# Optimization experiments

Hardware: AMD Instinct MI355X
Metric: run time of the kernel (lower is better)

## Reference

```python
"""Bidirectional hybrid encoder trunk: DEPTH pre-RMSNorm residual layers.

Each layer:
  xn = RMSNorm(x)
  [cq | ckv | k_rope | u | gate_logits] = xn @ W_in       (one combined input projection)
  branch A: multi-head latent attention (low-rank q / kv latents, decoupled shared rotary key,
            per-head QK RMS-norm, no mask) -> concat heads -> W_attn_up -> D_MODEL
  branch B: bidirectional S5 diagonal complex state-space layer (groups of 16 channels share a
            64-dim complex state, ZOH discretisation, associative scan forward and backward,
            y = Re(C_f s_f) + Re(C_b s_b) + D*u) -> GELU -> GLU to D_MODEL
  h = x + W_o( sigmoid(g_A) * A + sigmoid(g_B) * B )
  out = h + SwiGLU(RMSNorm(h))
Input  x: (BATCH, SEQ, D_MODEL) float32.  Output: (BATCH, SEQ, D_MODEL).
"""
import math
import jax
import jax.numpy as jnp
from jax import lax

D_MODEL = 1024
BATCH = 2
SEQ = 16384
DEPTH = 2

N_HEADS = 8
Q_LORA = 256
KV_LORA = 128
QK_NOPE = 64
QK_ROPE = 32
QK_DIM = QK_NOPE + QK_ROPE
V_DIM = 64
ATTN_WIDTH = N_HEADS * V_DIM
ROPE_THETA = 10000.0
Q_BLOCK = 128

D_SSM = 512
GROUP_CH = 16
N_GROUPS = D_SSM // GROUP_CH
STATE = 64
DT_MIN = 0.001
DT_MAX = 0.1

D_FF = ((8 * D_MODEL + 3 * 256 - 1) // (3 * 256)) * 256

IN_COLS = Q_LORA + KV_LORA + QK_ROPE + D_SSM + 2 * D_MODEL

EPS = 1e-6


def _rmsnorm(x, g):
    xf = x.astype(jnp.float32)
    y = xf * lax.rsqrt(jnp.mean(xf * xf, axis=-1, keepdims=True) + EPS)
    return (y * g.astype(jnp.float32)).astype(x.dtype)


def _rope(x, cos, sin):
    half = x.shape[-1] // 2
    x1, x2 = x[..., :half], x[..., half:]
    c = cos[None, :, None, :].astype(x.dtype)
    s = sin[None, :, None, :].astype(x.dtype)
    return jnp.concatenate([x1 * c - x2 * s, x2 * c + x1 * s], axis=-1)


def _mla(cq, ckv, k_rope, cos, sin, q_lat_g, w_uq, kv_lat_g, w_uk, w_uv, q_norm_g, k_norm_g):
    bsz, seq, _ = cq.shape
    cq = _rmsnorm(cq, q_lat_g)
    ckv = _rmsnorm(ckv, kv_lat_g)
    q = (cq @ w_uq).reshape(bsz, seq, N_HEADS, QK_DIM)
    k_nope = (ckv @ w_uk).reshape(bsz, seq, N_HEADS, QK_NOPE)
    v = (ckv @ w_uv).reshape(bsz, seq, N_HEADS, V_DIM)
    k_r = jnp.broadcast_to(k_rope[:, :, None, :], (bsz, seq, N_HEADS, QK_ROPE))
    k = jnp.concatenate([k_nope, k_r], axis=-1)
    q = _rmsnorm(q, q_norm_g)
    k = _rmsnorm(k, k_norm_g)
    q = jnp.concatenate([q[..., :QK_NOPE], _rope(q[..., QK_NOPE:], cos, sin)], axis=-1)
    k = jnp.concatenate([k[..., :QK_NOPE], _rope(k[..., QK_NOPE:], cos, sin)], axis=-1)
    scale = 1.0 / math.sqrt(QK_DIM)
    n_blk = seq // Q_BLOCK
    qb = q.reshape(bsz, n_blk, Q_BLOCK, N_HEADS, QK_DIM).transpose(1, 0, 2, 3, 4)

    def attend(qi):
        s = jnp.einsum('bqhd,bkhd->bhqk', qi, k, preferred_element_type=jnp.float32) * scale
        p = jax.nn.softmax(s, axis=-1)
        return jnp.einsum('bhqk,bkhv->bqhv', p.astype(v.dtype), v)

    o = lax.map(attend, qb)
    return o.transpose(1, 0, 2, 3, 4).reshape(bsz, seq, ATTN_WIDTH)


def _scan_combine(left, right):
    a1, b1 = left
    a2, b2 = right
    return a1 * a2, a2 * b1 + b2


def _s5_bidir(u, lam_re, lam_im, log_dt, b_re, b_im, c_re, c_im, d_skip):
    bsz, seq, _ = u.shape
    uf = u.astype(jnp.float32)
    ug = uf.reshape(bsz, seq, N_GROUPS, GROUP_CH).astype(jnp.complex64)
    y = d_skip.astype(jnp.float32) * uf
    for direction in range(2):
        lam = lax.complex(lam_re[direction].astype(jnp.float32), lam_im[direction].astype(jnp.float32))
        dt = jnp.exp(log_dt[direction].astype(jnp.float32))[:, None]
        lam_bar = jnp.exp(lam * dt)
        bmat = lax.complex(b_re[direction].astype(jnp.float32), b_im[direction].astype(jnp.float32))
        b_bar = ((lam_bar - 1.0) / lam)[..., None] * bmat
        bu = jnp.einsum('bsgc,gpc->bsgp', ug, b_bar)
        a = jnp.broadcast_to(lam_bar[None, None], (1, seq, N_GROUPS, STATE))
        _, states = lax.associative_scan(_scan_combine, (a, bu), reverse=(direction == 1), axis=1)
        cmat = lax.complex(c_re[direction].astype(jnp.float32), c_im[direction].astype(jnp.float32))
        y = y + jnp.real(jnp.einsum('bsgp,gcp->bsgc', states, cmat)).reshape(bsz, seq, D_SSM)
    return y.astype(u.dtype)


def _swiglu(x, w_gate, w_up, w_down):
    return (jax.nn.silu(x @ w_gate) * (x @ w_up)) @ w_down


def setup_inputs(seed: int = 0) -> dict:
    key = jax.random.key(seed)
    ks = jax.random.split(key, 32)

    def nrm(k, shape, fan_in):
        return jax.random.normal(k, shape, jnp.float32) * (fan_in ** -0.5)

    def gain(k, shape):
        return 1.0 + 0.02 * jax.random.normal(k, shape, jnp.float32)

    L = DEPTH
    n_idx = jnp.arange(STATE, dtype=jnp.float32)
    lam_re = -0.5 + 0.01 * jax.random.normal(ks[15], (L, 2, N_GROUPS, STATE), jnp.float32)
    lam_im = math.pi * n_idx + 0.01 * jax.random.normal(ks[16], (L, 2, N_GROUPS, STATE), jnp.float32)
    log_dt = jax.random.uniform(ks[17], (L, 2, N_GROUPS), jnp.float32,
                                minval=math.log(DT_MIN), maxval=math.log(DT_MAX))
    return {
        "x": jax.random.normal(ks[0], (BATCH, SEQ, D_MODEL), jnp.float32),
        "norm1_g": gain(ks[1], (L, D_MODEL)),
        "w_in": nrm(ks[2], (L, D_MODEL, IN_COLS), D_MODEL),
        "q_lat_g": gain(ks[3], (L, Q_LORA)),
        "w_uq": nrm(ks[4], (L, Q_LORA, N_HEADS * QK_DIM), Q_LORA),
        "kv_lat_g": gain(ks[5], (L, KV_LORA)),
        "w_uk": nrm(ks[6], (L, KV_LORA, N_HEADS * QK_NOPE), KV_LORA),
        "w_uv": nrm(ks[7], (L, KV_LORA, N_HEADS * V_DIM), KV_LORA),
        "q_norm_g": gain(ks[8], (L, QK_DIM)),
        "k_norm_g": gain(ks[9], (L, QK_DIM)),
        "w_attn_up": nrm(ks[10], (L, ATTN_WIDTH, D_MODEL), ATTN_WIDTH),
        "ssm_lam_re": lam_re,
        "ssm_lam_im": lam_im,
        "ssm_log_dt": log_dt,
        "ssm_b_re": nrm(ks[11], (L, 2, N_GROUPS, STATE, GROUP_CH), 2 * GROUP_CH),
        "ssm_b_im": nrm(ks[12], (L, 2, N_GROUPS, STATE, GROUP_CH), 2 * GROUP_CH),
        "ssm_c_re": nrm(ks[13], (L, 2, N_GROUPS, GROUP_CH, STATE), 2 * STATE),
        "ssm_c_im": nrm(ks[14], (L, 2, N_GROUPS, GROUP_CH, STATE), 2 * STATE),
        "ssm_d": jax.random.normal(ks[18], (L, D_SSM), jnp.float32),
        "w_glu": nrm(ks[19], (L, D_SSM, 2 * D_MODEL), D_SSM),
        "w_o": nrm(ks[20], (L, D_MODEL, D_MODEL), D_MODEL),
        "norm2_g": gain(ks[21], (L, D_MODEL)),
        "w_ffn_gate": nrm(ks[22], (L, D_MODEL, D_FF), D_MODEL),
        "w_ffn_up": nrm(ks[23], (L, D_MODEL, D_FF), D_MODEL),
        "w_ffn_down": nrm(ks[24], (L, D_FF, D_MODEL), D_FF),
    }


def reference(x, norm1_g, w_in, q_lat_g, w_uq, kv_lat_g, w_uk, w_uv, q_norm_g, k_norm_g,
              w_attn_up, ssm_lam_re, ssm_lam_im, ssm_log_dt, ssm_b_re, ssm_b_im, ssm_c_re,
              ssm_c_im, ssm_d, w_glu, w_o, norm2_g, w_ffn_gate, w_ffn_up, w_ffn_down):
    seq = x.shape[1]
    inv_freq = 1.0 / (ROPE_THETA ** (jnp.arange(0, QK_ROPE, 2, dtype=jnp.float32) / QK_ROPE))
    ang = jnp.arange(seq, dtype=jnp.float32)[:, None] * inv_freq[None, :]
    cos, sin = jnp.cos(ang), jnp.sin(ang)

    o1 = Q_LORA
    o2 = o1 + KV_LORA
    o3 = o2 + QK_ROPE
    o4 = o3 + D_SSM
    o5 = o4 + D_MODEL
    for l in range(DEPTH):
        xn = _rmsnorm(x, norm1_g[l])
        proj = xn @ w_in[l]
        cq, ckv, k_rope = proj[..., :o1], proj[..., o1:o2], proj[..., o2:o3]
        u = proj[..., o3:o4]
        gate_a = jax.nn.sigmoid(proj[..., o4:o5])
        gate_b = jax.nn.sigmoid(proj[..., o5:])

        attn = _mla(cq, ckv, k_rope, cos, sin, q_lat_g[l], w_uq[l], kv_lat_g[l], w_uk[l],
                    w_uv[l], q_norm_g[l], k_norm_g[l])
        branch_a = attn @ w_attn_up[l]

        y = _s5_bidir(u, ssm_lam_re[l], ssm_lam_im[l], ssm_log_dt[l], ssm_b_re[l], ssm_b_im[l],
                      ssm_c_re[l], ssm_c_im[l], ssm_d[l])
        z = jax.nn.gelu(y) @ w_glu[l]
        branch_b = z[..., :D_MODEL] * jax.nn.sigmoid(z[..., D_MODEL:])

        x = x + (gate_a * branch_a + gate_b * branch_b) @ w_o[l]
        x = x + _swiglu(_rmsnorm(x, norm2_g[l]), w_ffn_gate[l], w_ffn_up[l], w_ffn_down[l])
    return x
```

## Files before the change

kernel.hip:

```cpp
#include <hip/hip_runtime.h>
#include <hip/hip_cooperative_groups.h>
#include <cstdio>
#include <cstdint>
namespace cg = cooperative_groups;

#define LAS __attribute__((address_space(3)))
typedef unsigned short bf16_t;
typedef short bf16x8 __attribute__((ext_vector_type(8)));
typedef short s16x4 __attribute__((ext_vector_type(4)));
typedef float f32x4 __attribute__((ext_vector_type(4)));
typedef float f32x2 __attribute__((ext_vector_type(2)));
typedef float f32x16 __attribute__((ext_vector_type(16)));
typedef unsigned u32x4 __attribute__((ext_vector_type(4)));
typedef unsigned u32x2 __attribute__((ext_vector_type(2)));

constexpr int DM = 1024, BATCH = 2, SEQ = 16384, M = BATCH * SEQ, DEPTH = 2;
constexpr int NH = 8, QKD = 96, VD = 64;
constexpr int NG = 32, ST = 64;
constexpr int DFF = 2816;
constexpr int INC = 2976;
constexpr int PROJ_N = 3072;
constexpr int LDQ = 768, LDKV = 1280;
constexpr float EPS = 1e-6f;
constexpr int CHUNK = 512, NCH = SEQ / CHUNK;
// ... 6 lines not shown
constexpr size_t W_LAYER = 30 * MiB;
constexpr size_t W0 = 0, W1 = 6291456, W2 = 6684672, W3 = 7012352, W4 = 8585216, W5 = 10682368, W6 = 12779520, W7 = 24313856;
constexpr size_t WS_PROJ = 64 * MiB;
constexpr size_t WS_Q = 256 * MiB;
constexpr size_t WS_KV = 304 * MiB;
constexpr size_t WS_XN = 256 * MiB;
constexpr size_t WS_H = 256 * MiB;
constexpr size_t WS_YF = 384 * MiB;
constexpr size_t WS_MIX = 384 * MiB;
constexpr size_t WS_HN = 384 * MiB;
constexpr size_t WS_YG = 448 * MiB;
constexpr size_t WS_ATT = 480 * MiB;
constexpr size_t WS_END = 512 * MiB;
constexpr int LDS_BYTES = 131072 + 256;

struct Args { const float* in[25]; float* out; unsigned char* ws; int ph_lo, ph_hi; };

__device__ __forceinline__ unsigned cvt_pk_bf16(float lo, float hi) { unsigned r; asm("v_cvt_pk_bf16_f32 %0, %1, %2" : "=v"(r) : "v"(lo), "v"(hi)); return r; }
__device__ __forceinline__ float bf_lo(unsigned w) { return __uint_as_float(w << 16); }
__device__ __forceinline__ float bf_hi(unsigned w) { return __uint_as_float(w & 0xffff0000u); }
__device__ __forceinline__ float bf2f(bf16_t h) { return __uint_as_float(((unsigned)h) << 16); }
__device__ __forceinline__ bf16_t f2bf(float f) { return (bf16_t)(cvt_pk_bf16(f, 0.f) & 0xffffu); }
__device__ __forceinline__ float sigm(float x) { return __builtin_amdgcn_rcpf(1.f + __expf(-x)); }
__device__ __forceinline__ float wave_sum(float v) {
#pragma unroll
    for (int o = 1; o < 64; o <<= 1) v += __shfl_xor(v, o);
    return v;
}

namespace pg8 {
constexpr int BM = 256, BK = 64, HALF = 128, HTB = HALF * BK * 2, NXCD = 8, WGM = 8;
__host__ __device__ __forceinline__ int lds_byte(int r, int c) { const int st = (r >> 4) * 2 + (c >> 5), rr = r & 15, cc = c & 31, ob = rr * 64 + cc * 2; return st * 1024 + (ob ^ (((ob >> 9) & 1) << 5)); }
__host__ __device__ __forceinline__ void stage_rc(int b, int& R, int& C) { const int st = b / 1024, sb = b % 1024, swz = sb ^ (((sb >> 9) & 1) << 5); R = (st >> 1) * 16 + swz / 64; C = (st & 1) * 32 + (swz % 64) / 2; }
__host__ __device__ __forceinline__ int perm32(int rho) { const int n = rho >> 4, i = rho & 15; return 8 * (i >> 2) + 4 * n + (i & 3); }

struct Unit { int pm, pn; };
struct Gemm { const bf16_t* A; const bf16_t* Bt; int M, N, K, lda; };

struct StaticOrder {
    int nM, nN, nwg, G, c;
    __device__ void init(int M_, int N_, int G_, int c_) { nM = M_ / BM; nN = N_ / BM; nwg = nM * nN; G = G_; c = c_; }
    __device__ bool next(int i, Unit& u) const {
        const long L = (long)i * G + c; if (L >= nwg) return false;
        int wgid = (int)L; { const int q = nwg / NXCD, r = nwg % NXCD, xcd = wgid % NXCD, off = wgid / NXCD; wgid = (xcd < r ? xcd * (q + 1) : r * (q + 1) + (xcd - r) * q) + off; }
        const int nig = WGM * nN, gid = wgid / nig, fm = gid * WGM, gsz = (nM - fm) < WGM ? (nM - fm) : WGM;
        u.pm = fm + ((wgid % nig) % gsz); u.pn = (wgid % nig) / gsz; return true;
    }
};

typedef f32x4 Acc[2][2][4][2];

struct EpiBf {
    static constexpr bool PERM = true;
    bf16_t* O; int ldc; int sig_from;
    __device__ __forceinline__ void operator()(const Acc& acc, const Unit& u, int wr, int wc, int fr, int fq) const {
        const int row0 = u.pm * BM + wr * 64 + fr, col0 = u.pn * BM + wc * 32 + 8 * fq; const bool sg = u.pn >= sig_from;
#pragma unroll
        for (int ai = 0; ai < 2; ++ai)
#pragma unroll
            for (int m = 0; m < 4; ++m) { bf16_t* rowp = O + (size_t)(row0 + ai * HALF + m * 16) * ldc + col0;
#pragma unroll
                for (int bj = 0; bj < 2; ++bj) { f32x4 v0 = acc[ai][bj][m][0], v1 = acc[ai][bj][m][1];
                    if (sg) {
#pragma unroll
                        for (int i = 0; i < 4; ++i) { v0[i] = sigm(v0[i]); v1[i] = sigm(v1[i]); } }
                    u32x4 w; w.x = cvt_pk_bf16(v0[0], v0[1]); w.y = cvt_pk_bf16(v0[2], v0[3]); w.z = cvt_pk_bf16(v1[0], v1[1]); w.w = cvt_pk_bf16(v1[2], v1[3]);
                    *(u32x4*)(rowp + bj * HALF) = w; }
                asm volatile("" ::: "memory"); }
    }
};
template <int MODE> struct EpiPair {
    static constexpr bool PERM = true;
    bf16_t* O; int ldc; const bf16_t* gate; int ldg, goff;
    __device__ __forceinline__ void operator()(const Acc& acc, const Unit& u, int wr, int wc, int fr, int fq) const {
        const int row0 = u.pm * BM + wr * 64 + fr, j00 = u.pn * 128 + wc * 16 + 4 * fq;
#pragma unroll
        for (int ai = 0; ai < 2; ++ai)
#pragma unroll
            for (int m = 0; m < 4; ++m) { const size_t row = (size_t)(row0 + ai * HALF + m * 16);
#pragma unroll
                for (int bj = 0; bj < 2; ++bj) { const int j0 = j00 + bj * 64; const f32x4 a = acc[ai][bj][m][0], b = acc[ai][bj][m][1]; float o[4];
                    if (MODE == 0) { const u32x2 gw = *(const u32x2*)(gate + row * ldg + goff + j0);
                        const float g0 = bf_lo(gw.x), g1 = bf_hi(gw.x), g2 = bf_lo(gw.y), g3 = bf_hi(gw.y);
                        o[0] = g0 * a[0] * sigm(b[0]); o[1] = g1 * a[1] * sigm(b[1]); o[2] = g2 * a[2] * sigm(b[2]); o[3] = g3 * a[3] * sigm(b[3]);
                    } else {
#pragma unroll
                        for (int i = 0; i < 4; ++i) o[i] = a[i] * sigm(a[i]) * b[i]; }
                    u32x2 w; w.x = cvt_pk_bf16(o[0], o[1]); w.y = cvt_pk_bf16(o[2], o[3]);
                    *(u32x2*)(O + row * ldc + j0) = w; }
                asm volatile("" ::: "memory"); }
    }
};
struct EpiGateAcc {
    static constexpr bool PERM = true;
    bf16_t* O; int ldc; const bf16_t* gate; int ldg, goff;
    __device__ __forceinline__ void operator()(const Acc& acc, const Unit& u, int wr, int wc, int fr, int fq) const {
        const int row0 = u.pm * BM + wr * 64 + fr, col0 = u.pn * BM + wc * 32 + 8 * fq;
#pragma unroll
        for (int ai = 0; ai < 2; ++ai)
#pragma unroll
            for (int m = 0; m < 4; ++m) { const size_t row = (size_t)(row0 + ai * HALF + m * 16);
#pragma unroll
                for (int bj = 0; bj < 2; ++bj) { const int col = col0 + bj * HALF; const f32x4 v0 = acc[ai][bj][m][0], v1 = acc[ai][bj][m][1];
                    const u32x4 gw = *(const u32x4*)(gate + row * ldg + goff + col); const u32x4 mw = *(const u32x4*)(O + row * ldc + col);
                    u32x4 w;
                    w.x = cvt_pk_bf16(bf_lo(gw.x) * v0[0] + bf_lo(mw.x), bf_hi(gw.x) * v0[1] + bf_hi(mw.x));
                    w.y = cvt_pk_bf16(bf_lo(gw.y) * v0[2] + bf_lo(mw.y), bf_hi(gw.y) * v0[3] + bf_hi(mw.y));
                    w.z = cvt_pk_bf16(bf_lo(gw.z) * v1[0] + bf_lo(mw.z), bf_hi(gw.z) * v1[1] + bf_hi(mw.z));
                    w.w = cvt_pk_bf16(bf_lo(gw.w) * v1[2] + bf_lo(mw.w), bf_hi(gw.w) * v1[3] + bf_hi(mw.w));
                    *(u32x4*)(O + row * ldc + col) = w; }
                asm volatile("" ::: "memory"); }
    }
};
struct EpiRes {
    static constexpr bool PERM = false;
    const float* base; float* out;
    __device__ __forceinline__ void operator()(const Acc& acc, const Unit& u, int wr, int wc, int fr, int fq) const {
        const int row0 = u.pm * BM + wr * 64 + fr, col0 = u.pn * BM + wc * 32 + 4 * fq;
#pragma unroll
        for (int ai = 0; ai < 2; ++ai)
// ... 321 lines not shown
        SBAR();
        if (i > 0) VISSUE1(vb0 + s2 * (int)SHM_V);
        SBAR();
        QKREG(3, 6);
        SBAR();
        if (i > 0) { PVMMA0(); PVMMA1(); }
        asm volatile("s_waitcnt vmcnt(0)" ::: "memory");
        WRITEK(s2); WRITEV(s0);
        BARRIER();
        if (i + 1 < NT) KREAD(s1);
        { const int tk = (i + 3 < NT) ? i + 3 : NT - 1, tv = (i + 1 < NT) ? i + 1 : NT - 1; LOADK(tk * KVBLK); LOADV(tv * KVBLK); }
        const bool slow_ = partialSM_abs(p0, p1, mhat, alpha);
        finishSM(p0, p1, alpha, l_reg, pa0, pa1, pa2, pa3);
        if (slow_) RESC(alpha);
        BARRIER();
        { const int t = s0; s0 = s1; s1 = s2; s2 = t; }
    }
    VISSUE0(vb0 + s2 * (int)SHM_V); VISSUE1(vb0 + s2 * (int)SHM_V); PVMMA0(); PVMMA1();
    BARRIER();
    if (half == 0) BARRIER();
    if (hi == 0) li_l[r32] = l_reg; asm volatile("s_waitcnt lgkmcnt(0)" ::: "memory");
    float rli[16];
#pragma unroll
    for (int r = 0; r < 16; ++r) rli[r] = __builtin_amdgcn_rcpf(li_l[crow(r, hi)]);
    bf16_t* Ow = Ob + (long)(wid * QBLK) * ldo;
#pragma unroll
    for (int r = 0; r < 16; ++r) { int orow = crow(r, hi);
#pragma unroll
        for (int d0 = 0; d0 < 2; ++d0) Ow[(long)orow * ldo + d0 * 32 + r32] = f2bf(o[d0][r] * rli[r]); }
#undef KREAD
#undef VISSUE0
#undef VISSUE1
#undef VPK
#undef PVMMA0
#undef PVMMA1
#undef QKREG
#undef LOADK
#undef LOADV
#undef WRITEK
#undef WRITEV
#undef BARRIER
#undef RESC
}
#undef KSWZ
#undef SBAR
}

__device__ __forceinline__ float wsrc(const Args& a, int mat, int l, int k, int n) {
    switch (mat) {
    case 0: { const int s = (n < 416) ? n : ((n < 512) ? -1 : n - 96);
              return s < 0 ? 0.f : a.in[2][((size_t)l * DM + k) * INC + s] * a.in[1][l * DM + k]; }
    case 1: return a.in[4][((size_t)l * 256 + k) * 768 + n] * a.in[3][l * 256 + k];
    case 2: { const float g = a.in[5][l * 128 + k];
              if (n < 768) { const int h = n / 96, j = n % 96; return j < 64 ? a.in[6][((size_t)l * 128 + k) * 512 + h * 64 + j] * g : 0.f; }
              return a.in[7][((size_t)l * 128 + k) * 512 + (n - 768)] * g; }
    case 3: return a.in[10][((size_t)l * 512 + k) * 1024 + n];
    case 4: { const int s = ((n >> 2) & 1) * 1024 + (n >> 3) * 4 + (n & 3); return a.in[19][((size_t)l * 512 + k) * 2048 + s]; }
    case 5: return a.in[20][((size_t)l * 1024 + k) * 1024 + n];
    case 6: { const int j = (n >> 3) * 4 + (n & 3); const float* w = ((n >> 2) & 1) ? a.in[23] : a.in[22];
              return w[((size_t)l * 1024 + k) * DFF + j] * a.in[21][l * 1024 + k]; }
    default: return a.in[24][((size_t)l * DFF + k) * 1024 + n];
    }
}
__device__ __forceinline__ void transpose_item(const Args& a, int mat, int l, int Kd, int Nd, bf16_t* WT, LAS float* scr, int item, int lane) {
    const int nblk = Nd / 32, kb = item / nblk, nb = item % nblk, k0 = 64 * kb, n0 = 32 * nb;
    float tv[32];
#pragma unroll
    for (int i = 0; i < 32; ++i) tv[i] = wsrc(a, mat, l, k0 + 2 * i + (lane >> 5), n0 + (lane & 31));
#pragma unroll
    for (int i = 0; i < 32; ++i) scr[(2 * i + (lane >> 5)) * 33 + (lane & 31)] = tv[i];
    asm volatile("s_waitcnt lgkmcnt(0)" ::: "memory");
    const int c = lane & 7;
#pragma unroll
    for (int j = 0; j < 4; ++j) { const int n = (lane >> 3) + 8 * j; const LAS float* s = scr + (8 * c) * 33 + n;
        u32x4 o; o.x = cvt_pk_bf16(s[0 * 33], s[1 * 33]); o.y = cvt_pk_bf16(s[2 * 33], s[3 * 33]); o.z = cvt_pk_bf16(s[4 * 33], s[5 * 33]); o.w = cvt_pk_bf16(s[6 * 33], s[7 * 33]);
        *(u32x4*)(WT + (size_t)(n0 + n) * Kd + k0 + 8 * c) = o; }
    asm volatile("s_waitcnt lgkmcnt(0)" ::: "memory");
}
__device__ __forceinline__ void p0_prologue(const Args& a, LAS unsigned char* lds, int gw, int NGW, int wave, int lane) {
    LAS float* scr = (LAS float*)(lds + wave * 16384);
    constexpr int KD[8] = {1024, 256, 128, 512, 512, 1024, 1024, 2816};
    constexpr int ND[8] = {3072, 768, 1280, 1024, 2048, 1024, 5632, 1024};
    constexpr size_t WO[8] = {W0, W1, W2, W3, W4, W5, W6, W7};
    constexpr int IT[8] = {16 * 96, 4 * 24, 2 * 40, 8 * 32, 8 * 64, 16 * 32, 16 * 176, 44 * 32};
    constexpr int ITL = IT[0] + IT[1] + IT[2] + IT[3] + IT[4] + IT[5] + IT[6] + IT[7];
    for (int it = gw; it < DEPTH * ITL; it += NGW) {
        const int l = it / ITL; int r = it % ITL;
#pragma unroll
        for (int mt = 0; mt < 8; ++mt) {
            if (r >= 0 && r < IT[mt]) transpose_item(a, mt, l, KD[mt], ND[mt], (bf16_t*)(a.ws + WS_W + (size_t)l * W_LAYER + WO[mt]), scr, r, lane);
            r -= IT[mt];
        }
    }
    const int gt = gw * 64 + lane;
    if (gt < DEPTH * 2 * NG * ST) {
        const int ldg = gt / ST;
        const float lre = a.in[11][gt], lim = a.in[12][gt];
        const float dt = expf(a.in[13][ldg]);
        const float ar = lre * dt, ai = lim * dt;
        const float ea = expf(ar), cb = cosf(ai), sb = sinf(ai), sh = sinf(0.5f * ai);
        const float lbr = ea * cb, lbi = ea * sb;
        const float nr = expm1f(ar) * cb - 2.f * sh * sh, ni = ea * sb;
        const float den = 1.f / (lre * lre + lim * lim);
        const float cr = (nr * lre + ni * lim) * den, ci = (ni * lre - nr * lim) * den;
        ((f32x2*)(a.ws + WS_LAMB))[gt] = (f32x2){lbr, lbi};
        f32x2* bb = (f32x2*)(a.ws + WS_BBAR) + (size_t)gt * 16;
#pragma unroll
        for (int c = 0; c < 16; ++c) { const float br = a.in[14][(size_t)gt * 16 + c], bi = a.in[15][(size_t)gt * 16 + c];
            bb[c] = (f32x2){cr * br - ci * bi, cr * bi + ci * br}; }
    }
}

__device__ __forceinline__ void norm_row2(const float* xa, bf16_t* oa, const float* xb, bf16_t* ob, int lane) {
    const f32x4* ra = (const f32x4*)xa + lane; const f32x4* rb = (const f32x4*)xb + lane;
    f32x4 va[4], vb[4]; float sa = 0.f, sb = 0.f;
#pragma unroll
    for (int j = 0; j < 4; ++j) { va[j] = ra[64 * j]; vb[j] = rb[64 * j]; }
#pragma unroll
    for (int j = 0; j < 4; ++j) { sa += (va[j].x * va[j].x + va[j].y * va[j].y) + (va[j].z * va[j].z + va[j].w * va[j].w); sb += (vb[j].x * vb[j].x + vb[j].y * vb[j].y) + (vb[j].z * vb[j].z + vb[j].w * vb[j].w); }
#pragma unroll
    for (int o = 1; o < 64; o <<= 1) { sa += __shfl_xor(sa, o); sb += __shfl_xor(sb, o); }
    const float ia = 1.f / sqrtf(sa * (1.f / DM) + EPS), ib = 1.f / sqrtf(sb * (1.f / DM) + EPS);
    u32x2* pa = (u32x2*)oa + lane; u32x2* pb = (u32x2*)ob + lane;
#pragma unroll
    for (int j = 0; j < 4; ++j) { u32x2 w; w.x = cvt_pk_bf16(va[j].x * ia, va[j].y * ia); w.y = cvt_pk_bf16(va[j].z * ia, va[j].w * ia); pa[64 * j] = w;
        u32x2 z; z.x = cvt_pk_bf16(vb[j].x * ib, vb[j].y * ib); z.y = cvt_pk_bf16(vb[j].z * ib, vb[j].w * ib); pb[64 * j] = z; }
}
__device__ __forceinline__ void norm_row(const float* xrow, bf16_t* orow, int lane) {
    const f32x4* xr = (const f32x4*)xrow + lane;
    f32x4 v[4]; float s = 0.f;
#pragma unroll
    for (int j = 0; j < 4; ++j) { v[j] = xr[64 * j]; s += (v[j].x * v[j].x + v[j].y * v[j].y) + (v[j].z * v[j].z + v[j].w * v[j].w); }
    const float rinv = 1.f / sqrtf(wave_sum(s) * (1.f / DM) + EPS);
    u32x2* o8 = (u32x2*)orow + lane;
#pragma unroll
    for (int j = 0; j < 4; ++j) { u32x2 w; w.x = cvt_pk_bf16(v[j].x * rinv, v[j].y * rinv); w.y = cvt_pk_bf16(v[j].z * rinv, v[j].w * rinv); o8[64 * j] = w; }
}
// ... 118 lines not shown
                float bur = 0.f, bui = 0.f;
#pragma unroll
                for (int c2 = 0; c2 < 8; ++c2) { const float u0 = bf_lo(w[c2]), u1 = bf_hi(w[c2]);
                    bur = fmaf(bre[2 * c2], u0, bur); bui = fmaf(bim[2 * c2], u0, bui); bur = fmaf(bre[2 * c2 + 1], u1, bur); bui = fmaf(bim[2 * c2 + 1], u1, bui); }
                const float nr = lam.x * sr - lam.y * si + bur, ni = lam.x * si + lam.y * sr + bui; sr = nr; si = ni;
                if (FULL) { constexpr int dummy = 0; (void)dummy; const int slot = (DIR == 0) ? q : 3 - q;
#pragma unroll
                    for (int c = 0; c < 16; ++c) part[slot * 16 + c] = cre[c] * sr + cim[c] * si; }
            }
            if (FULL) {
#define RSTEP(NK, XM) { const bool upb = (lane & XM) != 0; _Pragma("unroll") for (int i = 0; i < NK; ++i) { const float keep = upb ? part[i + NK] : part[i]; const float send = upb ? part[i] : part[i + NK]; part[i] = keep + __shfl_xor(send, XM); } }
                RSTEP(32, 32) RSTEP(16, 16) RSTEP(8, 8) RSTEP(4, 4) RSTEP(2, 2) RSTEP(1, 1)
#undef RSTEP
                const int tb = (DIR == 0) ? t4 * 4 : 60 - t4 * 4;
                const size_t row = tok0 + tb + (lane >> 4); const int c = lane & 15;
                float* yf = (float*)(a.ws + WS_YF) + row * 512 + g * 16 + c;
                if (DIR == 0) { *yf = part[0]; }
                else { const float u = bf2f(PROJ[row * PROJ_N + 512 + g * 16 + c]);
                    const float y = part[0] + *yf + a.in[18][l * 512 + g * 16 + c] * u;
                    const float z2 = 1.5957691216057308f * (y + 0.044715f * y * y * y);
                    const float ge = y * (1.f - __builtin_amdgcn_rcpf(1.f + __expf(z2)));
                    ((bf16_t*)(a.ws + WS_YG))[row * 512 + g * 16 + c] = f2bf(ge); }
            }
        }
    }
    if (!FULL) E[(size_t)ch * ST] = (f32x2){sr, si};
}
constexpr int S5_ROWB = 272, S5_LDS_WAVE = 32 * S5_ROWB;
template <bool FULL, int DIR>
__device__ __forceinline__ void s5m_dir(const Args& a, int l, int b, int g, int ch, int lane, LAS unsigned char* sl) {
    const bf16_t* PROJ = (const bf16_t*)(a.ws + WS_PROJ);
    const int ldg = (l * 2 + DIR) * NG + g, p1 = lane & 31, hi = lane >> 5;
    float lr[2], li[2], p4r[2], p4i[2];
#pragma unroll
    for (int s = 0; s < 2; ++s) { const f32x2 lm = ((const f32x2*)(a.ws + WS_LAMB))[ldg * ST + 32 * s + p1]; lr[s] = lm.x; li[s] = lm.y;
        const float q2r = lm.x * lm.x - lm.y * lm.y, q2i = 2.f * lm.x * lm.y; p4r[s] = q2r * q2r - q2i * q2i; p4i[s] = 2.f * q2r * q2i; }
    bf16x8 bfr[4];
#pragma unroll
    for (int j = 0; j < 4; ++j) { const f32x4* bb = (const f32x4*)((const f32x2*)(a.ws + WS_BBAR) + ((size_t)(ldg * ST + 32 * (j & 1) + p1)) * 16 + 8 * hi);
        const f32x4 t0 = bb[0], t1 = bb[1], t2 = bb[2], t3 = bb[3];
        u32x4 w;
        if ((j >> 1) == 0) { w.x = cvt_pk_bf16(t0.x, t0.z); w.y = cvt_pk_bf16(t1.x, t1.z); w.z = cvt_pk_bf16(t2.x, t2.z); w.w = cvt_pk_bf16(t3.x, t3.z); }
        else               { w.x = cvt_pk_bf16(t0.y, t0.w); w.y = cvt_pk_bf16(t1.y, t1.w); w.z = cvt_pk_bf16(t2.y, t2.w); w.w = cvt_pk_bf16(t3.y, t3.w); }
        bfr[j] = __builtin_bit_cast(bf16x8, w); }
    bf16x8 cfr[4];
    if (FULL) { const int c = lane & 15, kq = lane >> 4;
#pragma unroll
        for (int ks = 0; ks < 4; ++ks) { const int n0 = 32 * ks + 8 * kq;
            const float* cp = (ks < 2) ? (a.in[16] + ((size_t)ldg * 16 + c) * ST + n0) : (a.in[17] + ((size_t)ldg * 16 + c) * ST + (n0 - 64));
            const f32x4 t0 = ((const f32x4*)cp)[0], t1 = ((const f32x4*)cp)[1]; const float sg = (ks < 2) ? 1.f : -1.f;
            u32x4 w; w.x = cvt_pk_bf16(sg * t0.x, sg * t0.y); w.y = cvt_pk_bf16(sg * t0.z, sg * t0.w); w.z = cvt_pk_bf16(sg * t1.x, sg * t1.y); w.w = cvt_pk_bf16(sg * t1.z, sg * t1.w);
            cfr[ks] = __builtin_bit_cast(bf16x8, w); } }
    float cr[2] = {0.f, 0.f}, ci[2] = {0.f, 0.f};
    f32x2* E = (f32x2*)(a.ws + WS_E) + ((size_t)((b * NG + g) * 2 + DIR) * NCH) * ST;
    if (FULL) {
#pragma unroll
        for (int s = 0; s < 2; ++s) { float pr = lr[s], pi = li[s];
#pragma unroll
            for (int i = 0; i < 9; ++i) { const float t = pr * pr - pi * pi; pi = 2.f * pr * pi; pr = t; }
            if (DIR == 0) { for (int j = 0; j < ch; ++j) { const f32x2 e = E[(size_t)j * ST + 32 * s + p1]; const float t = pr * cr[s] - pi * ci[s] + e.x; ci[s] = pr * ci[s] + pi * cr[s] + e.y; cr[s] = t; } }
            else { for (int j = NCH - 1; j > ch; --j) { const f32x2 e = E[(size_t)j * ST + 32 * s + p1]; const float t = pr * cr[s] - pi * ci[s] + e.x; ci[s] = pr * ci[s] + pi * cr[s] + e.y; cr[s] = t; } } }
    }
    const size_t row0 = (size_t)b * SEQ + (size_t)ch * CHUNK;
    bf16x8 ua_next;
    { const size_t tk0 = row0 + (size_t)((DIR == 0) ? 0 : (CHUNK / 32 - 1)) * 32; const size_t tkA = (DIR == 0) ? tk0 + p1 : tk0 + 31 - p1;
      ua_next = *(const bf16x8*)(PROJ + tkA * PROJ_N + 512 + g * 16 + 8 * hi); }
    for (int tile = 0; tile < CHUNK / 32; ++tile) {
        const int tt = (DIR == 0) ? tile : (CHUNK / 32 - 1 - tile);
        const size_t tok0 = row0 + (size_t)tt * 32;
        const bf16x8 ua = ua_next;
        { const int tn = (tile + 1 < CHUNK / 32) ? tile + 1 : tile; const int ttn = (DIR == 0) ? tn : (CHUNK / 32 - 1 - tn);
          const size_t tk0 = row0 + (size_t)ttn * 32; const size_t tkA = (DIR == 0) ? tk0 + p1 : tk0 + 31 - p1;
          ua_next = *(const bf16x8*)(PROJ + tkA * PROJ_N + 512 + g * 16 + 8 * hi); }
        f32x16 acc[4];
#pragma unroll
        for (int j = 0; j < 4; ++j) { f32x16 z = {}; acc[j] = __builtin_amdgcn_mfma_f32_32x32x16_bf16(ua, bfr[j], z, 0, 0, 0); }
        float er[2][4], ei[2][4], eor[2][4], eoi[2][4];
#pragma unroll
        for (int s = 0; s < 2; ++s)
#pragma unroll
            for (int q = 0; q < 4; ++q) { float xr = acc[s][4 * q], xi = acc[2 + s][4 * q];
#pragma unroll
                for (int i = 1; i < 4; ++i) { const float t = lr[s] * xr - li[s] * xi + acc[s][4 * q + i]; xi = lr[s] * xi + li[s] * xr + acc[2 + s][4 * q + i]; xr = t; }
                { auto rr = __builtin_amdgcn_permlane32_swap(__float_as_uint(xr), __float_as_uint(xr), false, false); er[s][q] = __uint_as_float(rr[0]); eor[s][q] = __uint_as_float(rr[1]); }
                { auto ri = __builtin_amdgcn_permlane32_swap(__float_as_uint(xi), __float_as_uint(xi), false, false); ei[s][q] = __uint_as_float(ri[0]); eoi[s][q] = __uint_as_float(ri[1]); } }
        float cinr[2][4], cini[2][4];
#pragma unroll
        for (int s = 0; s < 2; ++s) { float c_r = cr[s], c_i = ci[s];
#pragma unroll
            for (int q = 0; q < 4; ++q) {
                const float c0r = c_r, c0i = c_i;
                { const float t = p4r[s] * c_r - p4i[s] * c_i + er[s][q]; c_i = p4r[s] * c_i + p4i[s] * c_r + ei[s][q]; c_r = t; }
                const float c1r = c_r, c1i = c_i;
                { const float t = p4r[s] * c_r - p4i[s] * c_i + eor[s][q]; c_i = p4r[s] * c_i + p4i[s] * c_r + eoi[s][q]; c_r = t; }
                cinr[s][q] = hi ? c1r : c0r; cini[s][q] = hi ? c1i : c0i; }
            cr[s] = c_r; ci[s] = c_i; }
        if (FULL) {
#pragma unroll
            for (int s = 0; s < 2; ++s)
#pragma unroll
                for (int q = 0; q < 4; ++q) { float xr = cinr[s][q], xi = cini[s][q];
#pragma unroll
                    for (int i = 0; i < 4; ++i) { const float t = lr[s] * xr - li[s] * xi + acc[s][4 * q + i]; xi = lr[s] * xi + li[s] * xr + acc[2 + s][4 * q + i]; xr = t;
                        acc[s][4 * q + i] = xr; acc[2 + s][4 * q + i] = xi; } }
#pragma unroll
            for (int j = 0; j < 4; ++j)
#pragma unroll
                for (int r = 0; r < 16; r += 2) { const unsigned w2 = cvt_pk_bf16(acc[j][r], acc[j][r + 1]);
                    const int rho = (r & 3) + 8 * (r >> 2) + 4 * hi; const int rw0 = (DIR == 0) ? rho : 31 - rho, rw1 = (DIR == 0) ? rho + 1 : 30 - rho;
                    *(LAS bf16_t*)(sl + rw0 * S5_ROWB + (32 * j + p1) * 2) = (bf16_t)(w2 & 0xffffu);
                    *(LAS bf16_t*)(sl + rw1 * S5_ROWB + (32 * j + p1) * 2) = (bf16_t)(w2 >> 16); }
#pragma unroll
            for (int mt = 0; mt < 2; ++mt) { f32x4 y = {0.f, 0.f, 0.f, 0.f};
#pragma unroll
                for (int ks = 0; ks < 4; ++ks) { const bf16x8 af = *(const LAS bf16x8*)(sl + (16 * mt + (lane & 15)) * S5_ROWB + (32 * ks + 8 * (lane >> 4)) * 2);
                    y = __builtin_amdgcn_mfma_f32_16x16x32_bf16(af, cfr[ks], y, 0, 0, 0); }
                const int c = lane & 15;
#pragma unroll
                for (int rg = 0; rg < 4; ++rg) { const size_t row = tok0 + 16 * mt + 4 * (lane >> 4) + rg;
                    float* yf = (float*)(a.ws + WS_YF) + row * 512 + g * 16 + c;
                    if (DIR == 0) { *yf = y[rg]; }
                    else { const float u = bf2f(PROJ[row * PROJ_N + 512 + g * 16 + c]);
                        const float yy = y[rg] + *yf + a.in[18][l * 512 + g * 16 + c] * u;
                        const float z2 = 1.5957691216057308f * (yy + 0.044715f * yy * yy * yy);
                        const float ge = yy * (1.f - __builtin_amdgcn_rcpf(1.f + __expf(z2)));
                        ((bf16_t*)(a.ws + WS_YG))[row * 512 + g * 16 + c] = f2bf(ge); } } }
        }
    }
    if (!FULL) { if (hi == 0) {
// ... 55 lines not shown
        unsigned* bar = b.bar;
        __builtin_amdgcn_s_waitcnt(0);
        unsigned nloc = b.st[0], nx = b.st[1];
        if (nloc == 0u) { xcd_barrier_complete(bar, b.x, nloc, nx); b.st[0] = nloc; b.st[1] = nx; }
        const unsigned old = xb_add(&bar[XB_XSUB(b.x)], 1u);
        const unsigned gen = old / nloc;
        if (old + 1u == (gen + 1u) * nloc) {
            __builtin_amdgcn_fence(__ATOMIC_RELEASE, "agent");
            asm volatile("s_waitcnt vmcnt(0)" ::: "memory");
            const unsigned og = xb_add(&bar[XB_TOP], 1u);
            const unsigned tg = og / nx;
            if (og + 1u == (tg + 1u) * nx) xb_add(&bar[XB_TOPGEN], 1u);
            else XB_SPIN(xb_ld(&bar[XB_TOPGEN]) == tg, bar);
            __builtin_amdgcn_fence(__ATOMIC_ACQUIRE, "agent");
            xb_add(&bar[XB_XGEN(b.x)], 1u);
            asm volatile("s_waitcnt vmcnt(0)" ::: "memory");
        } else {
            XB_SPIN(xb_ld(&bar[XB_XGEN(b.x)]) == gen, bar);
            __builtin_amdgcn_fence(__ATOMIC_ACQUIRE, "agent");
            asm volatile("s_waitcnt vmcnt(0)" ::: "memory");
        }
    }
    __syncthreads();
}

constexpr int NPH_LAYER = 11, NPH = 1 + DEPTH * NPH_LAYER;
#ifndef PROBE_GEMM
#define PROBE_GEMM 0
#endif
template <class E_> __device__ __forceinline__ constexpr int gemm_rep_(const E_&) { return 1 + PROBE_GEMM; }
__device__ __forceinline__ constexpr int gemm_rep_(const pg8::EpiGateAcc&) { return 1; }
#define GEMM_REP(E) gemm_rep_(E)
#ifndef PROBE_ATT
#define PROBE_ATT 0
#endif
#ifndef PROBE_S5
#define PROBE_S5 0
#endif

template <int SP>
__device__ __forceinline__ void layer_phase(const Args& a, const int l, LAS unsigned char* ldsl, unsigned char* lds, const int G, const int bx, const int vcu, const int gw, const int NGW, const int lane_in) {
    int tid_ = threadIdx.x; asm volatile("" : "+v"(tid_));
    const int lane = tid_ & 63; (void)lane_in;
    unsigned char* ws = a.ws;
    const bf16_t* WL = (const bf16_t*)(ws + WS_W + (size_t)l * W_LAYER);
    const float* xin = (l == 0) ? a.in[0] : a.out;
    bf16_t* PROJ = (bf16_t*)(ws + WS_PROJ);
    if constexpr (SP == 0) {
        bf16_t* XN = (bf16_t*)(ws + WS_XN);
        for (int m = gw; m < M; m += 2 * NGW) { const int m2 = (m + NGW < M) ? m + NGW : m; norm_row2(xin + (size_t)m * DM, XN + (size_t)m * DM, xin + (size_t)m2 * DM, XN + (size_t)m2 * DM, lane); }
    } else if constexpr (SP == 1) {
        pg8::Gemm g{(const bf16_t*)(ws + WS_XN), (const bf16_t*)((const char*)WL + W0), M, PROJ_N, DM, DM};
        pg8::StaticOrder S; S.init(M, PROJ_N, G, bx);
        pg8::EpiBf E{PROJ, PROJ_N, 4};
        for (int rep_ = 0; rep_ < GEMM_REP(E); ++rep_) pg8::gemm_phase(ldsl, g, S, E);
    } else if constexpr (SP == 2) {
        { pg8::Gemm g{PROJ, (const bf16_t*)((const char*)WL + W1), M, 768, 256, PROJ_N};
          pg8::StaticOrder S; S.init(M, 768, G, bx);
          pg8::EpiBf E{(bf16_t*)(ws + WS_Q), LDQ, 1 << 30};
          for (int rep_ = 0; rep_ < GEMM_REP(E); ++rep_) pg8::gemm_phase(ldsl, g, S, E); }
        { pg8::Gemm g{PROJ + 256, (const bf16_t*)((const char*)WL + W2), M, 1280, 128, PROJ_N};
          pg8::StaticOrder S; S.init(M, 1280, G, (G % 16 == 0) ? (bx + G / 2) % G : bx);
          pg8::EpiBf E{(bf16_t*)(ws + WS_KV), LDKV, 1 << 30};
          for (int rep_ = 0; rep_ < GEMM_REP(E); ++rep_) pg8::gemm_phase(ldsl, g, S, E); }
        { int t2 = threadIdx.x; asm volatile("" : "+v"(t2)); const int lane2 = t2 & 63, wave2 = __builtin_amdgcn_readfirstlane(t2 >> 6);
        for (int rep = 0; rep < 1 + PROBE_S5; ++rep)
        for (int it = gw; it < BATCH * NG * NCH; it += NGW) s5_item<false>(a, l, it, lane2, ldsl + wave2 * S5_LDS_WAVE); }
    } else if constexpr (SP == 3) {
        for (int m = gw; m < M; m += NGW) postproc_row(a, l, m, lane);
    } else if constexpr (SP == 4) {
        bf16_t* Q = (bf16_t*)(ws + WS_Q); const bf16_t* KV = (const bf16_t*)(ws + WS_KV);
#if PROBE_ATT
        { bf16_t* DUM = (bf16_t*)(ws + WS_YF);
          for (int u = vcu; u < BATCH * NH * (SEQ / 256); u += G) {
            const int bh = u / (SEQ / 256), qb = u % (SEQ / 256), b = bh / NH, h = bh % NH;
            __syncthreads();
            bf16_t* Qb = Q + ((size_t)b * SEQ + (size_t)qb * 256) * LDQ + h * QKD;
            bf16_t* Ob = DUM + ((size_t)b * SEQ + (size_t)qb * 256) * LDQ + h * QKD;
            const bf16_t* Kh = KV + (size_t)b * SEQ * LDKV + h * QKD;
            const bf16_t* Vh = KV + (size_t)b * SEQ * LDKV + 768 + h * VD;
            att::attn_body(Qb, Kh, Vh, Ob, SEQ, (char*)lds);
          }
          cg::this_grid().sync(); }
#endif
        for (int u = vcu; u < BATCH * NH * (SEQ / 256); u += G) {
            const int bh = u / (SEQ / 256), qb = u % (SEQ / 256), b = bh / NH, h = bh % NH;
            __syncthreads();
            bf16_t* Qb = Q + ((size_t)b * SEQ + (size_t)qb * 256) * LDQ + h * QKD;
            const bf16_t* Kh = KV + (size_t)b * SEQ * LDKV + h * QKD;
            const bf16_t* Vh = KV + (size_t)b * SEQ * LDKV + 768 + h * VD;
            bf16_t* Ob = (bf16_t*)(ws + WS_ATT) + ((size_t)b * SEQ + (size_t)qb * 256) * 512 + h * VD;
            att::attn_pp(Qb, Kh, Vh, Ob, 512, SEQ, (char*)lds);
        }
        __syncthreads();
        { int t2 = threadIdx.x; asm volatile("" : "+v"(t2)); const int lane2 = t2 & 63, wave2 = __builtin_amdgcn_readfirstlane(t2 >> 6);
        for (int rep = 0; rep < 1 + PROBE_S5; ++rep)
        for (int it = gw; it < BATCH * NG * NCH; it += NGW) s5_item<true>(a, l, it, lane2, ldsl + wave2 * S5_LDS_WAVE); }
    } else if constexpr (SP == 5) {
        pg8::Gemm g{(const bf16_t*)(ws + WS_YG), (const bf16_t*)((const char*)WL + W4), M, 2048, 512, 512};
        pg8::StaticOrder S; S.init(M, 2048, G, bx);
        pg8::EpiPair<0> E{(bf16_t*)(ws + WS_MIX), DM, PROJ, PROJ_N, 2048};
        for (int rep_ = 0; rep_ < GEMM_REP(E); ++rep_) pg8::gemm_phase(ldsl, g, S, E);
    } else if constexpr (SP == 6) {
        pg8::Gemm g{(const bf16_t*)(ws + WS_ATT), (const bf16_t*)((const char*)WL + W3), M, 1024, 512, 512};
        pg8::StaticOrder S; S.init(M, 1024, G, bx);
        pg8::EpiGateAcc E{(bf16_t*)(ws + WS_MIX), DM, PROJ, PROJ_N, 1024};
        for (int rep_ = 0; rep_ < GEMM_REP(E); ++rep_) pg8::gemm_phase(ldsl, g, S, E);
    } else if constexpr (SP == 7) {
        pg8::Gemm g{(const bf16_t*)(ws + WS_MIX), (const bf16_t*)((const char*)WL + W5), M, 1024, 1024, DM};
        pg8::StaticOrder S; S.init(M, 1024, G, bx);
        pg8::EpiRes E{xin, (float*)(ws + WS_H)};
        for (int rep_ = 0; rep_ < GEMM_REP(E); ++rep_) pg8::gemm_phase(ldsl, g, S, E);
    } else if constexpr (SP == 8) {
        const float* H = (const float*)(ws + WS_H); bf16_t* HN = (bf16_t*)(ws + WS_HN);
        for (int m = gw; m < M; m += 2 * NGW) { const int m2 = (m + NGW < M) ? m + NGW : m; norm_row2(H + (size_t)m * DM, HN + (size_t)m * DM, H + (size_t)m2 * DM, HN + (size_t)m2 * DM, lane); }
    } else if constexpr (SP == 9) {
// ... 78 lines not shown
```

Before: 6.256 ms.

## Drop zero-padded KV columns from up-projection GEMM and shortcut S5 chunk-end state

The kv up-projection weight no longer carries zero padding columns for the rope slots. The GEMM now runs with N=1024 instead of 1280, and the epilogue remaps output columns into the padded 96-wide per-head K layout. The S5 non-full pass now forms the chunk-end state with precomputed lambda-power weights, a weighted reduction over the MFMA accumulators and a permlane swap, and skips the per-step scan. This saves MFMA work and scan arithmetic, but adds register pressure from the 64 weight floats per lane and changes the GEMM scheduling offset.

```diff
diff --git a/kernel.hip b/kernel.hip
--- a/kernel.hip
+++ b/kernel.hip
@@ -82,9 +82,11 @@
 
 struct EpiBf {
     static constexpr bool PERM = true;
-    bf16_t* O; int ldc; int sig_from;
+    bf16_t* O; int ldc; int sig_from; int kvmap;
     __device__ __forceinline__ void operator()(const Acc& acc, const Unit& u, int wr, int wc, int fr, int fq) const {
-        const int row0 = u.pm * BM + wr * 64 + fr, col0 = u.pn * BM + wc * 32 + 8 * fq; const bool sg = u.pn >= sig_from;
+        const int row0 = u.pm * BM + wr * 64 + fr, colg = u.pn * BM + wc * 32 + 8 * fq; const bool sg = u.pn >= sig_from;
+        const int col0 = !kvmap ? colg : (colg < 512 ? (colg >> 6) * 96 + (colg & 63) : colg + 256);
+        const int bjs = !kvmap ? HALF : (colg < 512 ? 192 : HALF);
 #pragma unroll
         for (int ai = 0; ai < 2; ++ai)
 #pragma unroll
@@ -95,7 +97,7 @@
 #pragma unroll
                         for (int i = 0; i < 4; ++i) { v0[i] = sigm(v0[i]); v1[i] = sigm(v1[i]); } }
                     u32x4 w; w.x = cvt_pk_bf16(v0[0], v0[1]); w.y = cvt_pk_bf16(v0[2], v0[3]); w.z = cvt_pk_bf16(v1[0], v1[1]); w.w = cvt_pk_bf16(v1[2], v1[3]);
-                    *(u32x4*)(rowp + bj * HALF) = w; }
+                    *(u32x4*)(rowp + bj * bjs) = w; }
                 asm volatile("" ::: "memory"); }
     }
 };
@@ -523,8 +525,7 @@
               return s < 0 ? 0.f : a.in[2][((size_t)l * DM + k) * INC + s] * a.in[1][l * DM + k]; }
     case 1: return a.in[4][((size_t)l * 256 + k) * 768 + n] * a.in[3][l * 256 + k];
     case 2: { const float g = a.in[5][l * 128 + k];
-              if (n < 768) { const int h = n / 96, j = n % 96; return j < 64 ? a.in[6][((size_t)l * 128 + k) * 512 + h * 64 + j] * g : 0.f; }
-              return a.in[7][((size_t)l * 128 + k) * 512 + (n - 768)] * g; }
+              return (n < 512 ? a.in[6][((size_t)l * 128 + k) * 512 + n] : a.in[7][((size_t)l * 128 + k) * 512 + (n - 512)]) * g; }
     case 3: return a.in[10][((size_t)l * 512 + k) * 1024 + n];
     case 4: { const int s = ((n >> 2) & 1) * 1024 + (n >> 3) * 4 + (n & 3); return a.in[19][((size_t)l * 512 + k) * 2048 + s]; }
     case 5: return a.in[20][((size_t)l * 1024 + k) * 1024 + n];
@@ -551,9 +552,9 @@
 __device__ __forceinline__ void p0_prologue(const Args& a, LAS unsigned char* lds, int gw, int NGW, int wave, int lane) {
     LAS float* scr = (LAS float*)(lds + wave * 16384);
     constexpr int KD[8] = {1024, 256, 128, 512, 512, 1024, 1024, 2816};
-    constexpr int ND[8] = {3072, 768, 1280, 1024, 2048, 1024, 5632, 1024};
+    constexpr int ND[8] = {3072, 768, 1024, 1024, 2048, 1024, 5632, 1024};
     constexpr size_t WO[8] = {W0, W1, W2, W3, W4, W5, W6, W7};
-    constexpr int IT[8] = {16 * 96, 4 * 24, 2 * 40, 8 * 32, 8 * 64, 16 * 32, 16 * 176, 44 * 32};
+    constexpr int IT[8] = {16 * 96, 4 * 24, 2 * 32, 8 * 32, 8 * 64, 16 * 32, 16 * 176, 44 * 32};
     constexpr int ITL = IT[0] + IT[1] + IT[2] + IT[3] + IT[4] + IT[5] + IT[6] + IT[7];
     for (int it = gw; it < DEPTH * ITL; it += NGW) {
         const int l = it / ITL; int r = it % ITL;
@@ -778,6 +779,27 @@
             u32x4 w; w.x = cvt_pk_bf16(sg * t0.x, sg * t0.y); w.y = cvt_pk_bf16(sg * t0.z, sg * t0.w); w.z = cvt_pk_bf16(sg * t1.x, sg * t1.y); w.w = cvt_pk_bf16(sg * t1.z, sg * t1.w);
             cfr[ks] = __builtin_bit_cast(bf16x8, w); } }
     float cr[2] = {0.f, 0.f}, ci[2] = {0.f, 0.f};
+    float wr_[2][16], wi_[2][16], p32r[2], p32i[2];
+    if (!FULL) {
+#pragma unroll
+        for (int s = 0; s < 2; ++s) {
+            float ar[4], ai[4], br[4], bi[4];
+            ar[0] = 1.f; ai[0] = 0.f;
+#pragma unroll
+            for (int j = 1; j < 4; ++j) { ar[j] = ar[j - 1] * lr[s] - ai[j - 1] * li[s]; ai[j] = ar[j - 1] * li[s] + ai[j - 1] * lr[s]; }
+            const float l8r = p4r[s] * p4r[s] - p4i[s] * p4i[s], l8i = 2.f * p4r[s] * p4i[s];
+            br[0] = 1.f; bi[0] = 0.f;
+#pragma unroll
+            for (int m = 1; m < 4; ++m) { br[m] = br[m - 1] * l8r - bi[m - 1] * l8i; bi[m] = br[m - 1] * l8i + bi[m - 1] * l8r; }
+            const float hr = hi ? 1.f : p4r[s], hi_ = hi ? 0.f : p4i[s];
+#pragma unroll
+            for (int r = 0; r < 16; ++r) { const int j = 3 - (r & 3), m = 3 - (r >> 2);
+                const float tr = ar[j] * br[m] - ai[j] * bi[m], ti = ar[j] * bi[m] + ai[j] * br[m];
+                wr_[s][r] = tr * hr - ti * hi_; wi_[s][r] = tr * hi_ + ti * hr; }
+            const float l16r = l8r * l8r - l8i * l8i, l16i = 2.f * l8r * l8i;
+            p32r[s] = l16r * l16r - l16i * l16i; p32i[s] = 2.f * l16r * l16i;
+        }
+    }
     f32x2* E = (f32x2*)(a.ws + WS_E) + ((size_t)((b * NG + g) * 2 + DIR) * NCH) * ST;
     if (FULL) {
 #pragma unroll
@@ -801,6 +823,19 @@
         f32x16 acc[4];
 #pragma unroll
         for (int j = 0; j < 4; ++j) { f32x16 z = {}; acc[j] = __builtin_amdgcn_mfma_f32_32x32x16_bf16(ua, bfr[j], z, 0, 0, 0); }
+        if (!FULL) {
+#pragma unroll
+            for (int s = 0; s < 2; ++s) { float e0r = 0.f, e0i = 0.f, e1r = 0.f, e1i = 0.f;
+#pragma unroll
+                for (int r = 0; r < 16; r += 2) {
+                    e0r += wr_[s][r] * acc[s][r] - wi_[s][r] * acc[2 + s][r];             e0i += wr_[s][r] * acc[2 + s][r] + wi_[s][r] * acc[s][r];
+                    e1r += wr_[s][r + 1] * acc[s][r + 1] - wi_[s][r + 1] * acc[2 + s][r + 1]; e1i += wr_[s][r + 1] * acc[2 + s][r + 1] + wi_[s][r + 1] * acc[s][r + 1]; }
+                float er_ = e0r + e1r, ei_ = e0i + e1i;
+                { auto rr = __builtin_amdgcn_permlane32_swap(__float_as_uint(er_), __float_as_uint(er_), false, false); er_ = __uint_as_float(rr[0]) + __uint_as_float(rr[1]); }
+                { auto ri = __builtin_amdgcn_permlane32_swap(__float_as_uint(ei_), __float_as_uint(ei_), false, false); ei_ = __uint_as_float(ri[0]) + __uint_as_float(ri[1]); }
+                const float t = p32r[s] * cr[s] - p32i[s] * ci[s] + er_; ci[s] = p32r[s] * ci[s] + p32i[s] * cr[s] + ei_; cr[s] = t; }
+            continue;
+        }
         float er[2][4], ei[2][4], eor[2][4], eoi[2][4];
 #pragma unroll
         for (int s = 0; s < 2; ++s)
@@ -962,16 +997,16 @@
     } else if constexpr (SP == 1) {
         pg8::Gemm g{(const bf16_t*)(ws + WS_XN), (const bf16_t*)((const char*)WL + W0), M, PROJ_N, DM, DM};
         pg8::StaticOrder S; S.init(M, PROJ_N, G, bx);
-        pg8::EpiBf E{PROJ, PROJ_N, 4};
+        pg8::EpiBf E{PROJ, PROJ_N, 4, 0};
         for (int rep_ = 0; rep_ < GEMM_REP(E); ++rep_) pg8::gemm_phase(ldsl, g, S, E);
     } else if constexpr (SP == 2) {
         { pg8::Gemm g{PROJ, (const bf16_t*)((const char*)WL + W1), M, 768, 256, PROJ_N};
           pg8::StaticOrder S; S.init(M, 768, G, bx);
-          pg8::EpiBf E{(bf16_t*)(ws + WS_Q), LDQ, 1 << 30};
+          pg8::EpiBf E{(bf16_t*)(ws + WS_Q), LDQ, 1 << 30, 0};
           for (int rep_ = 0; rep_ < GEMM_REP(E); ++rep_) pg8::gemm_phase(ldsl, g, S, E); }
-        { pg8::Gemm g{PROJ + 256, (const bf16_t*)((const char*)WL + W2), M, 1280, 128, PROJ_N};
-          pg8::StaticOrder S; S.init(M, 1280, G, (G % 16 == 0) ? (bx + G / 2) % G : bx);
-          pg8::EpiBf E{(bf16_t*)(ws + WS_KV), LDKV, 1 << 30};
+        { pg8::Gemm g{PROJ + 256, (const bf16_t*)((const char*)WL + W2), M, 1024, 128, PROJ_N};
+          pg8::StaticOrder S; S.init(M, 1024, G, bx);
+          pg8::EpiBf E{(bf16_t*)(ws + WS_KV), LDKV, 1 << 30, 1};
           for (int rep_ = 0; rep_ < GEMM_REP(E); ++rep_) pg8::gemm_phase(ldsl, g, S, E); }
         { int t2 = threadIdx.x; asm volatile("" : "+v"(t2)); const int lane2 = t2 & 63, wave2 = __builtin_amdgcn_readfirstlane(t2 >> 6);
         for (int rep = 0; rep < 1 + PROBE_S5; ++rep)
```

Measured after the change: 6.194 ms, median of 2. No clear change (-1.0%).
